# Kernel optimization log

Hardware: AMD Instinct MI355X
Metric: run time of the kernel (lower is better)

## Reference

```python
import math, functools
import jax, jax.numpy as jnp
from jax import lax
import numpy as np

D_MODEL = 2048
BATCH = 16
SEQ = 256
DEPTH = 2
DEC_BATCH = 8
DEC_SEQ = 1024
PAST_LEN = 512

GRID_W = 64
N_EVEN = (DEPTH + 1) // 2
N_ODD = DEPTH // 2
HEAD_DIM = 128
HA = 8
NOPE_DIM = 128
ROPE_DIM = 64
V_DIM = 128
QK_DIM = NOPE_DIM + ROPE_DIM
Q_LORA = 512
KV_LORA = 512
HB = 8
NA_KH = 8
NA_KW = 16
HC = 16
KVH_C = 4
GROUPS_C = HC // KVH_C
WINDOW = 128
WINDOW_BLOCK = 128
D_FF = 5632
N_MOD = 9
IN_EVEN = Q_LORA + KV_LORA + ROPE_DIM + 3 * HB * HEAD_DIM
MIX_EVEN = HA * V_DIM + HB * HEAD_DIM
IN_ODD = HC * HEAD_DIM + 2 * KVH_C * HEAD_DIM
MIX_ODD = HC * HEAD_DIM
ROPE_THETA = 10000.0
EPS = 1e-6
NEG_INF = -1e30
QBLOCK = 128


def rms_norm(x, g):
    xf = x.astype(jnp.float32)
    xf = xf * lax.rsqrt(jnp.mean(xf * xf, axis=-1, keepdims=True) + EPS)
    return (xf * g.astype(jnp.float32)).astype(x.dtype)


def modulate(x, g, shift, scale):
    return rms_norm(x, g) * (1 + scale) + shift


def modulation(cond, ada_w, ada_b):
    m = jax.nn.silu(cond) @ ada_w + ada_b
    return jnp.split(m[:, None, :], N_MOD, axis=-1)


def swiglu(h, w_in, w_out):
    gate, up = jnp.split(h @ w_in, 2, axis=-1)
    return (jax.nn.silu(gate) * up) @ w_out


def axial_rope(x):
    S, R = x.shape[1], x.shape[-1]
    half = R // 2
    nf = half // 2
    t = jnp.arange(S)
    inv_freq = ROPE_THETA ** (-jnp.arange(nf, dtype=jnp.float32) / nf)

    def rot(xa, pos):
        ang = pos.astype(jnp.float32)[:, None] * inv_freq[None, :]
        cos = jnp.cos(ang)[None, :, None, :]
        sin = jnp.sin(ang)[None, :, None, :]
        xa = xa.astype(jnp.float32)
        x1, x2 = xa[..., :nf], xa[..., nf:]
        return jnp.concatenate([x1 * cos - x2 * sin, x1 * sin + x2 * cos], axis=-1)

    out = jnp.concatenate([rot(x[..., :half], t // GRID_W), rot(x[..., half:], t % GRID_W)], axis=-1)
    return out.astype(x.dtype)


def rope_tail(x, n_rot):
    return jnp.concatenate([x[..., :-n_rot], axial_rope(x[..., -n_rot:])], axis=-1)


def blocked_attention(q, k, v, scale, sink=None):
    B, S = q.shape[:2]
    nq = S // QBLOCK
    qb = q.reshape(B, nq, QBLOCK, *q.shape[2:]).swapaxes(0, 1)

    def one(qblk):
        s = jnp.einsum('bqhgd,bthd->bhgqt', qblk, k).astype(jnp.float32) * scale
        if sink is not None:
            s_sink = jnp.broadcast_to(sink[None, :, :, None, None].astype(jnp.float32), s.shape[:-1] + (1,))
            s = jnp.concatenate([s, s_sink], axis=-1)
        p = jax.nn.softmax(s, axis=-1)
        if sink is not None:
            p = p[..., :-1]
        return jnp.einsum('bhgqt,bthd->bqhgd', p.astype(v.dtype), v)

    out = lax.map(one, qb)
    return out.swapaxes(0, 1).reshape(B, S, *out.shape[3:])


def neighborhood_attention(q, k, v, k_ctx, v_ctx, rpb):
    B, S, H, Dh = q.shape
    rows = S // GRID_W
    kh = min(NA_KH, rows)
    kw = NA_KW
    ncb = GRID_W // kw
    cbw = 2 * kw
    scale = 1.0 / math.sqrt(Dh)
    qg = q.reshape(B, rows, GRID_W, H, Dh)
    kg = k.reshape(B, rows, GRID_W, H, Dh)
    vg = v.reshape(B, rows, GRID_W, H, Dh)
    band_start = np.clip(np.arange(ncb) * kw - kw // 2, 0, GRID_W - cbw)
    key_col = band_start[:, None] + np.arange(cbw)[None, :]
    q_col = np.arange(ncb)[:, None] * kw + np.arange(kw)[None, :]
    win_start = np.clip(q_col - kw // 2, 0, GRID_W - kw)
    kc = key_col[:, None, :]
    col_valid = jnp.asarray((kc >= win_start[..., None]) & (kc < win_start[..., None] + kw))
    col_off = np.clip(kc - q_col[..., None], -(NA_KW - 1), NA_KW - 1) + (NA_KW - 1)
    col_bias = rpb[:, :, col_off]

    def one_row(r):
        rs = jnp.clip(r - kh // 2, 0, rows - kh)
        k_band = lax.dynamic_slice_in_dim(kg, rs, kh, axis=1)[:, :, key_col]
        v_band = lax.dynamic_slice_in_dim(vg, rs, kh, axis=1)[:, :, key_col]
        q_r = lax.dynamic_index_in_dim(qg, r, axis=1, keepdims=False).reshape(B, ncb, kw, H, Dh)
        s_loc = jnp.einsum('bjqhd,bajchd->bjqhac', q_r, k_band).astype(jnp.float32) * scale
        row_off = rs + jnp.arange(kh) - r + (NA_KH - 1)
        bias = col_bias[:, row_off].transpose(2, 3, 0, 1, 4).astype(jnp.float32)
        s_loc = jnp.where(col_valid[:, :, None, None, :], s_loc + bias, NEG_INF)
        s_loc = s_loc.reshape(B, ncb, kw, H, kh * cbw)
        s_ctx = jnp.einsum('bjqhd,blhd->bjqhl', q_r, k_ctx).astype(jnp.float32) * scale
        p = jax.nn.softmax(jnp.concatenate([s_loc, s_ctx], axis=-1), axis=-1).astype(v.dtype)
        p_loc = p[..., :kh * cbw].reshape(B, ncb, kw, H, kh, cbw)
        p_ctx = p[..., kh * cbw:]
        out = (jnp.einsum('bjqhac,bajchd->bjqhd', p_loc, v_band)
               + jnp.einsum('bjqhl,blhd->bjqhd', p_ctx, v_ctx))
        return out.reshape(B, GRID_W, H, Dh)

    out = lax.map(one_row, jnp.arange(rows))
    return out.transpose(1, 0, 2, 3, 4).reshape(B, S, H, Dh)


def windowed_attention(q, k, v, k_ctx, v_ctx, sink):
    B, S, KVH, G, Dh = q.shape
    wb = WINDOW_BLOCK
    nb = S // wb
    scale = 1.0 / math.sqrt(Dh)
    pad = ((0, 0), (wb, wb), (0, 0), (0, 0))
    kp = jnp.pad(k, pad).reshape(B, nb + 2, wb, KVH, Dh)
    vp = jnp.pad(v, pad).reshape(B, nb + 2, wb, KVH, Dh)
    k_band = jnp.concatenate([kp[:, :-2], kp[:, 1:-1], kp[:, 2:]], axis=2)
    v_band = jnp.concatenate([vp[:, :-2], vp[:, 1:-1], vp[:, 2:]], axis=2)
    qb = q.reshape(B, nb, wb, KVH, G, Dh)

    def one_block(args):
        qblk, kblk, vblk, n = args
        s_loc = jnp.einsum('bqhgd,bthd->bhgqt', qblk, kblk).astype(jnp.float32) * scale
        kabs = n * wb - wb + jnp.arange(3 * wb)
        qabs = n * wb + jnp.arange(wb)
        valid = (jnp.abs(qabs[:, None] - kabs[None, :]) <= WINDOW) & (kabs[None, :] >= 0) & (kabs[None, :] < S)
        s_loc = jnp.where(valid, s_loc, NEG_INF)
        s_ctx = jnp.einsum('bqhgd,blhd->bhgql', qblk, k_ctx).astype(jnp.float32) * scale
        s_sink = jnp.broadcast_to(sink[None, :, :, None, None].astype(jnp.float32), (B, KVH, G, wb, 1))
        p = jax.nn.softmax(jnp.concatenate([s_loc, s_ctx, s_sink], axis=-1), axis=-1).astype(v.dtype)
        return (jnp.einsum('bhgqt,bthd->bqhgd', p[..., :3 * wb], vblk)
                + jnp.einsum('bhgql,blhd->bqhgd', p[..., 3 * wb:-1], v_ctx))

    out = lax.map(one_block, (qb.swapaxes(0, 1), k_band.swapaxes(0, 1), v_band.swapaxes(0, 1), jnp.arange(nb)))
    return out.swapaxes(0, 1).reshape(B, S, KVH, G, Dh)


def even_projections(h, w_in, q_norm, w_q_up, kv_norm, mla_qk_norm, na_qk_norm):
    B, T, _ = h.shape
    i0 = Q_LORA
    i1 = i0 + KV_LORA
    i2 = i1 + ROPE_DIM
    i3 = i2 + HB * HEAD_DIM
    i4 = i3 + HB * HEAD_DIM
    cq, ckv, k_rope, qn, kn, vn = jnp.split(h @ w_in, [i0, i1, i2, i3, i4], axis=-1)
    q_mla = (rms_norm(cq, q_norm) @ w_q_up).reshape(B, T, HA, QK_DIM)
    q_mla = rms_norm(q_mla, mla_qk_norm[0])
    ckv = rms_norm(ckv, kv_norm)
    q_na = rms_norm(qn.reshape(B, T, HB, HEAD_DIM), na_qk_norm[0])
    k_na = rms_norm(kn.reshape(B, T, HB, HEAD_DIM), na_qk_norm[1])
    v_na = vn.reshape(B, T, HB, HEAD_DIM)
    return q_mla, ckv, k_rope, q_na, k_na, v_na


def mla_keys_values(ckv, k_rope, w_kv_up, k_norm):
    B, T, _ = ckv.shape
    kv = (ckv @ w_kv_up).reshape(B, T, HA, NOPE_DIM + V_DIM)
    k = jnp.concatenate([kv[..., :NOPE_DIM], jnp.broadcast_to(k_rope[:, :, None, :], (B, T, HA, ROPE_DIM))], axis=-1)
    return rms_norm(k, k_norm), kv[..., NOPE_DIM:]


def even_mixer_context(w_in, w_out, q_norm, w_q_up, kv_norm, w_kv_up, mla_qk_norm, na_qk_norm, h):
    B, T, _ = h.shape
    q_mla, ckv, k_rope, q_na, k_na, v_na = even_projections(h, w_in, q_norm, w_q_up, kv_norm, mla_qk_norm, na_qk_norm)
    k_mla, v_mla = mla_keys_values(ckv, k_rope, w_kv_up, mla_qk_norm[1])
    o_mla = blocked_attention(q_mla[:, :, :, None], k_mla, v_mla, 1.0 / math.sqrt(QK_DIM))
    o_na = blocked_attention(q_na[:, :, :, None], k_na, v_na, 1.0 / math.sqrt(HEAD_DIM))
    y = jnp.concatenate([o_mla.reshape(B, T, HA * V_DIM), o_na.reshape(B, T, HB * HEAD_DIM)], axis=-1) @ w_out
    return y, (ckv, k_rope, k_na, v_na)


def even_mixer_latent(cache_ckv, cache_krope, cache_k, cache_v, rpb, w_in, w_out, q_norm, w_q_up, kv_norm, w_kv_up,
                      mla_qk_norm, na_qk_norm, h):
    B, S, _ = h.shape
    q_mla, ckv, k_rope, q_na, k_na, v_na = even_projections(h, w_in, q_norm, w_q_up, kv_norm, mla_qk_norm, na_qk_norm)
    k_lat, v_lat = mla_keys_values(ckv, k_rope, w_kv_up, mla_qk_norm[1])
    q_mla = rope_tail(q_mla, ROPE_DIM)
    k_lat = rope_tail(k_lat, ROPE_DIM)
    k_ctx, v_ctx = mla_keys_values(cache_ckv, cache_krope, w_kv_up, mla_qk_norm[1])
    o_mla = blocked_attention(q_mla[:, :, :, None], jnp.concatenate([k_lat, k_ctx], axis=1),
                              jnp.concatenate([v_lat, v_ctx], axis=1), 1.0 / math.sqrt(QK_DIM))
    o_na = neighborhood_attention(q_na, k_na, v_na, cache_k, cache_v, rpb)
    y = jnp.concatenate([o_mla.reshape(B, S, HA * V_DIM), o_na.reshape(B, S, HB * HEAD_DIM)], axis=-1) @ w_out
    return y, ()


def odd_projections(h, w_in, qk_norm):
    B, T, _ = h.shape
    q, k, v = jnp.split(h @ w_in, [HC * HEAD_DIM, (HC + KVH_C) * HEAD_DIM], axis=-1)
    q = rms_norm(q.reshape(B, T, HC, HEAD_DIM), qk_norm[0])
    k = rms_norm(k.reshape(B, T, KVH_C, HEAD_DIM), qk_norm[1])
    return q, k, v.reshape(B, T, KVH_C, HEAD_DIM)


def odd_mixer_context(w_in, w_out, qk_norm, sink, h):
    B, T, _ = h.shape
    q, k, v = odd_projections(h, w_in, qk_norm)
    o = blocked_attention(q.reshape(B, T, KVH_C, GROUPS_C, HEAD_DIM), k, v, 1.0 / math.sqrt(HEAD_DIM),
                          sink=sink.reshape(KVH_C, GROUPS_C))
    return o.reshape(B, T, MIX_ODD) @ w_out, (k, v)


def odd_mixer_latent(cache_k, cache_v, w_in, w_out, qk_norm, sink, h):
    B, S, _ = h.shape
    q, k, v = odd_projections(h, w_in, qk_norm)
    q = axial_rope(q)
    k = axial_rope(k)
    o = windowed_attention(q.reshape(B, S, KVH_C, GROUPS_C, HEAD_DIM), k, v, cache_k, cache_v,
                           sink.reshape(KVH_C, GROUPS_C))
    return o.reshape(B, S, MIX_ODD) @ w_out, ()


# ... rest of the reference not shown
```

## Files before the change

### kernel.hip

```cpp
#include <hip/hip_runtime.h>
#include <cstdio>
#include <cstdint>

#ifndef MK_ONE_LAUNCH
#define MK_ONE_LAUNCH 1
#endif

#define COMMA ,
#define GAS __attribute__((address_space(1)))
#define LAS __attribute__((address_space(3)))
typedef unsigned short bf16_t;
typedef short bf16x8 __attribute__((ext_vector_type(8)));
typedef float f32x4 __attribute__((ext_vector_type(4)));
typedef float f32x16 __attribute__((ext_vector_type(16)));
typedef unsigned u32x4 __attribute__((ext_vector_type(4)));
typedef unsigned u32x2 __attribute__((ext_vector_type(2)));

namespace pg8 {
constexpr int BM = 256, BK = 64, HALF = 128, HTB = HALF * BK * 2, STAGE_BYTES = 8 * HTB, NXCD = 8, WGM = 8;
__host__ __device__ __forceinline__ int lds_byte(int r, int c) { const int st = (r >> 4) * 2 + (c >> 5), rr = r & 15, cc = c & 31, ob = rr * 64 + cc * 2; return st * 1024 + (ob ^ (((ob >> 9) & 1) << 5)); }
__host__ __device__ __forceinline__ void stage_rc(int b, int& R, int& C) { const int st = b / 1024, sb = b % 1024, swz = sb ^ (((sb >> 9) & 1) << 5); R = (st >> 1) * 16 + swz / 64; C = (st & 1) * 32 + (swz % 64) / 2; }
__host__ __device__ __forceinline__ int perm32(int rho) { const int n = rho >> 4, i = rho & 15; return 8 * (i >> 2) + 4 * n + (i & 3); }
struct Unit { int pm, pn, kt0, nkt, part; };
struct Gemm { const bf16_t* A; const bf16_t* Bt; int M, N, K; };
// ... 158 lines not shown
    if constexpr (Sched::S > 1) {
    constexpr int NG = 8 / Sched::S;
    const int tid = threadIdx.x, wid = __builtin_amdgcn_readfirstlane(tid >> 6), lane = tid & 63, wr = wid >> 2, wc = wid & 3, fr = lane & 15, fq = lane >> 4;
    for (int b = blockIdx.x; b < Sched::rem * Sched::S; b += Sched::G) {
        const int r = b % Sched::rem, q = b / Sched::rem;
        const Unit u = Sched::unit_of(Sched::nfull + r, 0, Sched::nt, -1);
        f32x4 v[NG][2][2];
#pragma unroll
        for (int gi = 0; gi < NG; ++gi)
#pragma unroll
            for (int bj = 0; bj < 2; ++bj)
#pragma unroll
                for (int n = 0; n < 2; ++n) v[gi][bj][n] = (f32x4){0.f, 0.f, 0.f, 0.f};
#pragma unroll
        for (int gi = 0; gi < NG; ++gi) { const int g = q * NG + gi, ai = g >> 2, m = g & 3;
#pragma unroll
            for (int p = 0; p < Sched::S; ++p) {
                const bf16_t* sp = (const bf16_t*)slab + (size_t)(r + p * Sched::rem) * 65536 + (size_t)tid * 8;
#pragma unroll
                for (int bj = 0; bj < 2; ++bj) { const u32x4 w = *(const u32x4*)(sp + (size_t)(((ai * 2 + bj) * 4 + m) * 4096));
                    v[gi][bj][0] += (f32x4){__builtin_bit_cast(float, w.x << 16), __builtin_bit_cast(float, w.x & 0xffff0000u), __builtin_bit_cast(float, w.y << 16), __builtin_bit_cast(float, w.y & 0xffff0000u)};
                    v[gi][bj][1] += (f32x4){__builtin_bit_cast(float, w.z << 16), __builtin_bit_cast(float, w.z & 0xffff0000u), __builtin_bit_cast(float, w.w << 16), __builtin_bit_cast(float, w.w & 0xffff0000u)}; } } }
        const auto cx = E.begin(u, wr, wc, fr, fq);
#pragma unroll
        for (int gi = 0; gi < NG; ++gi) { const int g = q * NG + gi; E.rows(cx, v[gi], u, g >> 2, g & 3, wr, wc, fr, fq); }
    }
    }
}
}

constexpr int DM = 2048, NTOK = 12288, NCTX = 4096, DFF = 5632, NFF2 = 11264;
constexpr int IN_EVEN = 4160, IN_EVEN_P = 4096, IN_ODD = 3072;
constexpr int NMOD = 18432;
constexpr float EPS = 1e-6f;
constexpr float LOG2E = 1.4426950408889634f;

constexpr size_t O_X = 0, O_CKV = 25165824, O_KROPE = 27262976, O_NAK = 27525120, O_NAV = 31719424, O_GK = 35913728, O_GV = 38010880, O_END = 40108032;

constexpr size_t MiB = 1u << 20;
constexpr size_t WS_CTL = 0;
constexpr size_t WS_MODS = 2 * MiB;
constexpr size_t CTL_ZERO_BYTES = 4 * MiB;
constexpr size_t WS_WFI = 4 * MiB;
constexpr size_t WS_WFO = WS_WFI + 176 * MiB;
constexpr size_t WS_WEI = WS_WFO + 88 * MiB;
constexpr size_t WS_WQU = WS_WEI + 17 * MiB;
constexpr size_t WS_WKU = WS_WQU + 2 * MiB;
constexpr size_t WS_WEO = WS_WKU + 2 * MiB;
constexpr size_t WS_WOI = WS_WEO + 8 * MiB;
constexpr size_t WS_WOO = WS_WOI + 12 * MiB;
constexpr size_t WS_H = WS_WOO + 8 * MiB;
constexpr size_t WS_ACT = WS_H + 48 * MiB;
constexpr size_t WS_P = WS_ACT + 132 * MiB;
constexpr size_t WS_QM = WS_P + 204 * MiB;
constexpr size_t WS_CQN = WS_QM + 72 * MiB;
constexpr size_t WS_CKVA = WS_CQN + 12 * MiB;
constexpr size_t WS_QA = WS_CKVA + 16 * MiB;
constexpr size_t WS_QNA = WS_QA + 48 * MiB;
constexpr size_t WS_KM_CTX = WS_QNA + 24 * MiB;
constexpr size_t WS_KM_LAT = WS_KM_CTX + 12 * MiB;
constexpr size_t WS_KM_CAC = WS_KM_LAT + 24 * MiB;
constexpr size_t WS_VM_CTX = WS_KM_CAC + 12 * MiB;
constexpr size_t WS_VM_LAT = WS_VM_CTX + 8 * MiB;
constexpr size_t WS_VM_CAC = WS_VM_LAT + 16 * MiB;
constexpr size_t WS_KN_CTX = WS_VM_CAC + 8 * MiB;
constexpr size_t WS_KN_LAT = WS_KN_CTX + 8 * MiB;
constexpr size_t WS_KN_CAC = WS_KN_LAT + 16 * MiB;
constexpr size_t WS_VN_CTX = WS_KN_CAC + 8 * MiB;
constexpr size_t WS_VN_LAT = WS_VN_CTX + 8 * MiB;
constexpr size_t WS_VN_CAC = WS_VN_LAT + 16 * MiB;
constexpr size_t WS_KG_CTX = WS_VN_CAC + 8 * MiB;
constexpr size_t WS_KG_LAT = WS_KG_CTX + 4 * MiB;
constexpr size_t WS_KG_CAC = WS_KG_LAT + 8 * MiB;
constexpr size_t WS_VG_CTX = WS_KG_CAC + 4 * MiB;
constexpr size_t WS_VG_LAT = WS_VG_CTX + 4 * MiB;
constexpr size_t WS_VG_CAC = WS_VG_LAT + 8 * MiB;
constexpr size_t WS_O = WS_VG_CAC + 4 * MiB;
constexpr size_t WS_KROPE = WS_O + 48 * MiB;
constexpr size_t WS_END = WS_KROPE + 4 * MiB;
constexpr int CW_BAR = 4096;

constexpr int RING_BYTES = 131072;
constexpr int LDSCTL_OFF = RING_BYTES;
constexpr int LDS_BYTES = 147456;

__device__ __forceinline__ unsigned f2bf(float f) { unsigned u = __builtin_bit_cast(unsigned, f); return (u + 0x7fffu + ((u >> 16) & 1u)) >> 16; }
__device__ __forceinline__ unsigned pk2(float lo, float hi) { return pg8::cvt_pk_bf16(lo, hi); }
__device__ __forceinline__ float wave_sum(float v) {
#pragma unroll
    for (int o = 1; o < 64; o <<= 1) v += __shfl_xor(v, o);
    return v;
}
__device__ __forceinline__ float fast_exp2(float x) { return __builtin_amdgcn_exp2f(x); }
__device__ __forceinline__ float fast_rcp(float x) { return __builtin_amdgcn_rcpf(x); }
__device__ __forceinline__ float silu_f(float g) { return g * fast_rcp(1.0f + fast_exp2(-g * LOG2E)); }
__device__ __forceinline__ float sin_rev(float rev) { return __builtin_amdgcn_sinf(rev); }
__device__ __forceinline__ float cos_rev(float rev) { return __builtin_amdgcn_cosf(rev); }

#define XB_TMO      128
#define XB_XCNT(j)  (256  + 64 * (j))
#define XB_XSUB(j)  (1280 + 64 * (j))
#define XB_XGEN(j)  (2304 + 64 * (j))
#define XB_TOP      3328
#define XB_TOPGEN   3392
#define XCD_BAR_WORDS 3456
#define XB_SPIN_CAP (1u << 18)
// ... 165 lines not shown
        __syncthreads();
    }
}

__device__ __forceinline__ void p0_cacheK_item(const float* src, int H, bf16_t* dstbase, int item, int lane) {
    const int t32 = item & 15, bh = item >> 4, b = bh / H, h = bh % H;
    bf16_t* dst = dstbase + (size_t)bh * (512 * 128);
#pragma unroll
    for (int it = 0; it < 8; ++it) { const int idx = it * 64 + lane, kl = idx >> 4, c8 = idx & 15, key = t32 * 32 + kl;
        const float* s = src + ((size_t)(b * 512 + key) * H + h) * 128 + c8 * 8;
        const f32x4 a = *(const f32x4*)s, bb = *(const f32x4*)(s + 4);
        u32x4 w; w.x = pk2(a[0], a[1]); w.y = pk2(a[2], a[3]); w.z = pk2(bb[0], bb[1]); w.w = pk2(bb[2], bb[3]);
        *(u32x4*)(dst + k_chunk_off(128, key, c8)) = w; }
}
__device__ __forceinline__ void p0_cacheV_item(const float* src, int H, bf16_t* dstbase, int item, int lane) {
    const int t32 = item & 15, bh = item >> 4, b = bh / H, h = bh % H;
    vt_tile_write(src + ((size_t)(b * 512 + t32 * 32) * H + h) * 128, (size_t)H * 128, dstbase + (size_t)bh * (512 * 128) + (size_t)t32 * 4096, lane);
}

__device__ __forceinline__ void phase_prologue(Frame& F) {
    phase_mods(F);
    LAS float* scr = (LAS float*)(F.lds + F.wave * 16384);
    constexpr int I_FI = 32 * 352, I_FO = 88 * 64, I_EI = 32 * 130, I_QU = 8 * 48, I_KU = 8 * 64, I_EO = 32 * 64, I_OI = 32 * 96, I_OO = 32 * 64;
    constexpr int I_PAD = 0, I_CKV = 1024, I_NK = 1024, I_NV = 1024, I_GK = 512, I_GV = 512;
    constexpr int NITEMS = 4 * I_FI + 4 * I_FO + I_EI + I_QU + I_KU + I_EO + I_OI + I_OO + I_PAD + I_CKV + I_NK + I_NV + I_GK + I_GV;
    unsigned char* ws = F.ws;
    for (int it = F.gw; it < NITEMS; it += F.NGW) {
        int r = it;
        if (r < 4 * I_FI) { const int m = r / I_FI; p0_transpose_item(F.a->in[IN_FFI] + (size_t)m * DM * NFF2, DM, NFF2, (bf16_t*)(ws + WS_WFI) + (size_t)m * NFF2 * DM, 1, scr, r % I_FI, F.lane); continue; } r -= 4 * I_FI;
        if (r < 4 * I_FO) { const int m = r / I_FO; p0_transpose_item(F.a->in[IN_FFO] + (size_t)m * DFF * DM, DFF, DM, (bf16_t*)(ws + WS_WFO) + (size_t)m * DM * DFF, 0, scr, r % I_FO, F.lane); continue; } r -= 4 * I_FO;
        if (r < I_EI) { p0_transpose_item(F.a->in[IN_EWI], DM, IN_EVEN, (bf16_t*)(ws + WS_WEI), 2, scr, r, F.lane); continue; } r -= I_EI;
        if (r < I_QU) { p0_transpose_item(F.a->in[IN_WQUP], 512, 1536, (bf16_t*)(ws + WS_WQU), 0, scr, r, F.lane); continue; } r -= I_QU;
        if (r < I_KU) { p0_transpose_item(F.a->in[IN_WKVUP], 512, 2048, (bf16_t*)(ws + WS_WKU), 0, scr, r, F.lane); continue; } r -= I_KU;
        if (r < I_EO) { p0_transpose_item(F.a->in[IN_EWO], DM, DM, (bf16_t*)(ws + WS_WEO), 0, scr, r, F.lane); continue; } r -= I_EO;
        if (r < I_OI) { p0_transpose_item(F.a->in[IN_OWI], DM, IN_ODD, (bf16_t*)(ws + WS_WOI), 0, scr, r, F.lane); continue; } r -= I_OI;
        if (r < I_OO) { p0_transpose_item(F.a->in[IN_OWO], DM, DM, (bf16_t*)(ws + WS_WOO), 0, scr, r, F.lane); continue; } r -= I_OO;
        if (r < I_PAD) { u32x4* p = (u32x4*)((bf16_t*)(ws + WS_WEI) + (size_t)(IN_EVEN + r) * DM); const u32x4 z = {0u, 0u, 0u, 0u};
#pragma unroll
            for (int j = 0; j < 4; ++j) p[j * 64 + F.lane] = z; continue; } r -= I_PAD;
        if (r < I_CKV) {
#pragma unroll
            for (int j = 0; j < 4; ++j) { const int row = 4 * r + j; const float* s = F.a->in[IN_C_CKV] + (size_t)row * 512 + 8 * F.lane;
                const f32x4 a = *(const f32x4*)s, b = *(const f32x4*)(s + 4);
                u32x4 w; w.x = pk2(a[0], a[1]); w.y = pk2(a[2], a[3]); w.z = pk2(b[0], b[1]); w.w = pk2(b[2], b[3]);
                *(u32x4*)((bf16_t*)(ws + WS_CKVA) + (size_t)(NTOK + row) * 512 + 8 * F.lane) = w; }
            continue; } r -= I_CKV;
        if (r < I_NK) { p0_cacheK_item(F.a->in[IN_C_NAK], 8, (bf16_t*)(ws + WS_KN_CAC), r, F.lane); continue; } r -= I_NK;
        if (r < I_NV) { p0_cacheV_item(F.a->in[IN_C_NAV], 8, (bf16_t*)(ws + WS_VN_CAC), r, F.lane); continue; } r -= I_NV;
        if (r < I_GK) { p0_cacheK_item(F.a->in[IN_C_GK], 4, (bf16_t*)(ws + WS_KG_CAC), r, F.lane); continue; } r -= I_GK;
        p0_cacheV_item(F.a->in[IN_C_GV], 4, (bf16_t*)(ws + WS_VG_CAC), r, F.lane);
    }
}

__device__ __forceinline__ const float* x_in_row(Frame& F, int t) { return t < NCTX ? F.a->in[IN_XP] + (size_t)t * DM : F.a->in[IN_XS] + (size_t)(t - NCTX) * DM; }
__device__ __forceinline__ void phase_norm(Frame& F, bool from_input, int layer, int sub) {
    const float* g = F.a->in[IN_NORMG] + (size_t)(layer * 3 + sub) * DM;
    bf16_t* H = (bf16_t*)(F.ws + WS_H);
    const int lane = opaque_v(F.lane);
    for (int t = F.gw; t < NTOK; t += F.NGW) {
        const float* xr = from_input ? x_in_row(F, t) : F.out + (size_t)t * DM;
        const float* md = (const float*)(F.ws + WS_MODS) + ((size_t)layer * 9 + tok_mb(t)) * NMOD + (size_t)(3 * sub) * DM;
        f32x4 v[8]; float ss = 0.f;
#pragma unroll
        for (int j = 0; j < 8; ++j) { v[j] = *(const f32x4*)(xr + 256 * j + 4 * lane); ss += (v[j][0] * v[j][0] + v[j][1] * v[j][1]) + (v[j][2] * v[j][2] + v[j][3] * v[j][3]); }
        const float rstd = __builtin_amdgcn_rsqf(wave_sum(ss) * (1.0f / DM) + EPS);
#pragma unroll
        for (int j = 0; j < 8; ++j) { const int c = 256 * j + 4 * lane;
            const f32x4 gg = *(const f32x4*)(g + c), sh = *(const f32x4*)(md + c), sc = *(const f32x4*)(md + DM + c);
            const f32x4 y = (v[j] * rstd * gg) * (sc + 1.0f) + sh;
            u32x2 w; w.x = pk2(y[0], y[1]); w.y = pk2(y[2], y[3]);
            *(u32x2*)(H + (size_t)t * DM + c) = w; }
    }
}

struct EpiSwiGLU {
    static constexpr bool PERM = true;
    bf16_t* O;
    struct Ctx { int row0, col0; };
    __device__ __forceinline__ Ctx begin(const pg8::Unit& u, int wr, int wc, int fr, int fq) const { return Ctx{u.pm * 256 + wr * 64 + fr, u.pn * 128 + wc * 32 + 8 * fq}; }
    __device__ __forceinline__ void rows(const Ctx& c, const f32x4 (&v)[2][2], const pg8::Unit&, int ai, int m, int, int, int, int) const {
        float r[8];
#pragma unroll
        for (int n = 0; n < 2; ++n)
#pragma unroll
            for (int j = 0; j < 4; ++j) r[4 * n + j] = silu_f(v[0][n][j]) * v[1][n][j];
        u32x4 w; w.x = pk2(r[0], r[1]); w.y = pk2(r[2], r[3]); w.z = pk2(r[4], r[5]); w.w = pk2(r[6], r[7]);
        *(u32x4*)(O + (size_t)(c.row0 + ai * 128 + m * 16) * DFF + c.col0) = w;
    }
};
struct EpiResid {
    static constexpr bool PERM = false;
    const float* xp; const float* xs; bool from_input; float* out; const float* gate_base; float coef;
    struct Ctx { const float* xin; f32x4 gv[2][2]; int row0, col0; };
    __device__ __forceinline__ Ctx begin(const pg8::Unit& u, int wr, int wc, int fr, int fq) const {
        Ctx c; const int rowt = u.pm * 256; c.row0 = rowt + wr * 64 + fr; c.col0 = u.pn * 256 + wc * 32 + 4 * fq;
        const float* gt = gate_base + (size_t)tok_mb(rowt) * NMOD;
        c.xin = from_input ? (rowt < NCTX ? xp : xs - (size_t)NCTX * DM) : out;
#pragma unroll
        for (int bj = 0; bj < 2; ++bj)
#pragma unroll
            for (int n = 0; n < 2; ++n) c.gv[bj][n] = *(const f32x4*)(gt + c.col0 + bj * 128 + n * 16) * coef;
        return c;
    }
    __device__ __forceinline__ void rows(const Ctx& c, const f32x4 (&v)[2][2], const pg8::Unit&, int ai, int m, int, int, int, int) const {
        const size_t off = (size_t)(c.row0 + ai * 128 + m * 16) * DM + c.col0;
#pragma unroll
        for (int bj = 0; bj < 2; ++bj)
#pragma unroll
            for (int n = 0; n < 2; ++n) { const f32x4 xv = *(const f32x4*)(c.xin + off + bj * 128 + n * 16);
                *(f32x4*)(out + off + bj * 128 + n * 16) = xv + c.gv[bj][n] * v[bj][n]; }
        asm volatile("" ::: "memory");
    }
};
struct EpiBf16 {
    static constexpr bool PERM = true;
    bf16_t* C; int ldc;
    struct Ctx { int row0, col0; };
    __device__ __forceinline__ Ctx begin(const pg8::Unit& u, int wr, int wc, int fr, int fq) const { return Ctx{u.pm * 256 + wr * 64 + fr, u.pn * 256 + wc * 32 + 8 * fq}; }
    __device__ __forceinline__ void rows(const Ctx& c, const f32x4 (&v)[2][2], const pg8::Unit&, int ai, int m, int, int, int, int) const {
        bf16_t* rowp = C + (size_t)(c.row0 + ai * 128 + m * 16) * ldc + c.col0;
#pragma unroll
        for (int bj = 0; bj < 2; ++bj) { u32x4 w; w.x = pk2(v[bj][0][0], v[bj][0][1]); w.y = pk2(v[bj][0][2], v[bj][0][3]); w.z = pk2(v[bj][1][0], v[bj][1][1]); w.w = pk2(v[bj][1][2], v[bj][1][3]);
            *(u32x4*)(rowp + bj * 128) = w; }
    }
};
struct EpiF32 {
    static constexpr bool PERM = false;
    float* C; int ldc;
    struct Ctx { int row0, col0; };
    __device__ __forceinline__ Ctx begin(const pg8::Unit& u, int wr, int wc, int fr, int fq) const { return Ctx{u.pm * 256 + wr * 64 + fr, u.pn * 256 + wc * 32 + 4 * fq}; }
    __device__ __forceinline__ void rows(const Ctx& c, const f32x4 (&v)[2][2], const pg8::Unit&, int ai, int m, int, int, int, int) const {
        float* rowp = C + (size_t)(c.row0 + ai * 128 + m * 16) * ldc + c.col0;
#pragma unroll
        for (int bj = 0; bj < 2; ++bj)
#pragma unroll
            for (int n = 0; n < 2; ++n) *(f32x4*)(rowp + bj * 128 + n * 16) = v[bj][n];
    }
};

__device__ __forceinline__ void load8(const float* p, float (&v)[8]) { const f32x4 a = *(const f32x4*)p, b = *(const f32x4*)(p + 4); v[0] = a[0]; v[1] = a[1]; v[2] = a[2]; v[3] = a[3]; v[4] = b[0]; v[5] = b[1]; v[6] = b[2]; v[7] = b[3]; }
__device__ __forceinline__ void load8h(const bf16_t* p, float (&v)[8]) { const u32x4 w = *(const u32x4*)p;
    v[0] = __builtin_bit_cast(float, w.x << 16); v[1] = __builtin_bit_cast(float, w.x & 0xffff0000u); v[2] = __builtin_bit_cast(float, w.y << 16); v[3] = __builtin_bit_cast(float, w.y & 0xffff0000u);
    v[4] = __builtin_bit_cast(float, w.z << 16); v[5] = __builtin_bit_cast(float, w.z & 0xffff0000u); v[6] = __builtin_bit_cast(float, w.w << 16); v[7] = __builtin_bit_cast(float, w.w & 0xffff0000u); }
__device__ __forceinline__ u32x4 pack8(const float (&v)[8]) { u32x4 w; w.x = pk2(v[0], v[1]); w.y = pk2(v[2], v[3]); w.z = pk2(v[4], v[5]); w.w = pk2(v[6], v[7]); return w; }
__device__ __forceinline__ void store8f(float* p, const float (&v)[8]) { *(f32x4*)p = (f32x4){v[0], v[1], v[2], v[3]}; *(f32x4*)(p + 4) = (f32x4){v[4], v[5], v[6], v[7]}; }
template <int W> __device__ __forceinline__ float group_sum(float v) {
#pragma unroll
    for (int o = 1; o < W; o <<= 1) v += __shfl_xor(v, o);
    return v;
}

__device__ __forceinline__ void phase_post1_even(Frame& F) {
    const bf16_t* P = (const bf16_t*)(F.ws + WS_P);
    const float* qn_g = F.a->in[IN_QNORM]; const float* kvn_g = F.a->in[IN_KVNORM]; const float* naq_g = F.a->in[IN_NAQK]; const float* nak_g = F.a->in[IN_NAQK] + 128;
    bf16_t* CQN = (bf16_t*)(F.ws + WS_CQN); bf16_t* CKVA = (bf16_t*)(F.ws + WS_CKVA); bf16_t* QNA = (bf16_t*)(F.ws + WS_QNA);
    constexpr int NVT_CTX = 16 * 8 * 8, NVT_LAT = 8 * 8 * 32, NKR = NTOK / 16;
    for (int it = F.gw; it < NKR; it += F.NGW) {
        const int t0 = it * 16, lane = F.lane, lr = lane & 15, lq = lane >> 4;
        const bf16_t* ap = (const bf16_t*)(F.ws + WS_H) + (size_t)(t0 + lr) * DM + 8 * lq;
        const bf16_t* bp = (const bf16_t*)(F.ws + WS_WEI) + (size_t)(4096 + lr) * DM + 8 * lq;
        f32x4 acc[4];
#pragma unroll
        for (int j = 0; j < 4; ++j) acc[j] = (f32x4){0.f, 0.f, 0.f, 0.f};
#pragma unroll 8
        for (int kk = 0; kk < 64; ++kk) {
            const bf16x8 af = *(const bf16x8*)(ap + kk * 32);
#pragma unroll
            for (int j = 0; j < 4; ++j) { const bf16x8 bf = *(const bf16x8*)(bp + (size_t)j * 16 * DM + kk * 32); acc[j] = __builtin_amdgcn_mfma_f32_16x16x32_bf16(af, bf, acc[j], 0, 0, 0); }
        }
        float* kr = (float*)(F.ws + WS_KROPE);
#pragma unroll
        for (int j = 0; j < 4; ++j)
#pragma unroll
            for (int r = 0; r < 4; ++r) { const int t = t0 + 4 * lq + r, c = 16 * j + lr; kr[(size_t)t * 64 + c] = acc[j][r]; if (t < NCTX) F.out[O_KROPE + (size_t)t * 64 + c] = acc[j][r]; }
    }
    for (int it = F.gw; it < NTOK + NVT_CTX + NVT_LAT; it += F.NGW) {
        if (it < NTOK) {
            const int t = it, lane = F.lane; const bf16_t* pr = P + (size_t)t * IN_EVEN_P; const bool ctx = t < NCTX;
            float v[8], g[8];
            load8h(pr + 8 * lane, v); float ss = 0.f;
#pragma unroll
            for (int i = 0; i < 8; ++i) ss += v[i] * v[i];
            float rstd = __builtin_amdgcn_rsqf(wave_sum(ss) * (1.0f / 512) + EPS);
            load8(qn_g + 8 * lane, g);
#pragma unroll
            for (int i = 0; i < 8; ++i) v[i] = v[i] * rstd * g[i];
            *(u32x4*)(CQN + (size_t)t * 512 + 8 * lane) = pack8(v);
            load8h(pr + 512 + 8 * lane, v); ss = 0.f;
#pragma unroll
            for (int i = 0; i < 8; ++i) ss += v[i] * v[i];
            rstd = __builtin_amdgcn_rsqf(wave_sum(ss) * (1.0f / 512) + EPS);
            load8(kvn_g + 8 * lane, g);
#pragma unroll
            for (int i = 0; i < 8; ++i) v[i] = v[i] * rstd * g[i];
            if (ctx) store8f(F.out + O_CKV + (size_t)t * 512 + 8 * lane, v);
            *(u32x4*)(CKVA + (size_t)t * 512 + 8 * lane) = pack8(v);
// ... 355 lines not shown
    asm volatile("s_waitcnt vmcnt(0) lgkmcnt(0)" ::: "memory"); __syncthreads();
}
__device__ __forceinline__ void phase_attn_odd(Frame& F) {
    bf16_t* O = (bf16_t*)(F.ws + WS_O); const bf16_t* QA = (const bf16_t*)(F.ws + WS_QA);
    const int wave = F.wave, lane = F.lane, tid = F.tid;
    WgUnit G; WvUnit U; U.has_sink = 1; U.qcol0 = 0; U.qpitch = 2048; U.scale = 0.08838834764831845f;
    const int vcu = (F.G % 8 == 0) ? ((int)blockIdx.x % 8) * (F.G / 8) + (int)blockIdx.x / 8 : (int)blockIdx.x;
    const float* sink = F.a->in[IN_SINK];
    for (int u = vcu; u < 512; u += F.G) { const int bk = u >> 4, q64 = u & 15, b = bk >> 2, kvh = bk & 3, g = wave >> 1, hq = kvh * 4 + g, qs = q64 * 64 + (wave & 1) * 32, t0 = NCTX + b * 1024 + qs;
        U.qb = QA; U.qoff = (unsigned)(t0 * 2048 + hq * 128); U.ob = O; U.ooff = (unsigned)(t0 * DM + hq * 128); U.qpos = qs; U.sink = sink[hq];
        G.kc = (const bf16_t*)(F.ws + WS_KG_CAC) + (size_t)bk * (512 * 128); G.vc = (const bf16_t*)(F.ws + WS_VG_CAC) + (size_t)bk * (512 * 128); G.nctx = 8;
        G.kl = (const bf16_t*)(F.ws + WS_KG_LAT) + (size_t)bk * (1024 * 128); G.vl = (const bf16_t*)(F.ws + WS_VG_LAT) + (size_t)bk * (1024 * 128);
        G.t_lo = q64 - 2 < 0 ? 0 : q64 - 2; G.t_hi = (q64 + 2 > 15 ? 15 : q64 + 2) + 1; U.w_lo = G.t_lo; U.w_hi = G.t_hi;
        attn_wg_unit<128, 1>(F.lds, G, U, nullptr, tid, wave, lane); }
    G.nctx = 0; G.kc = nullptr; G.vc = nullptr; G.t_lo = 0; G.t_hi = 4; U.w_lo = 0; U.w_hi = 4;
    for (int u = vcu; u < 256; u += F.G) { const int bk = u >> 2, q64 = u & 3, b = bk >> 2, kvh = bk & 3, g = wave >> 1, hq = kvh * 4 + g, qs = q64 * 64 + (wave & 1) * 32, t0 = b * 256 + qs;
        U.qb = QA; U.qoff = (unsigned)(t0 * 2048 + hq * 128); U.ob = O; U.ooff = (unsigned)(t0 * DM + hq * 128); U.qpos = 0; U.sink = sink[hq];
        G.kl = (const bf16_t*)(F.ws + WS_KG_CTX) + (size_t)bk * (256 * 128); G.vl = (const bf16_t*)(F.ws + WS_VG_CTX) + (size_t)bk * (256 * 128);
        attn_wg_unit<128, 0>(F.lds, G, U, nullptr, tid, wave, lane); }
    asm volatile("s_waitcnt vmcnt(0) lgkmcnt(0)" ::: "memory"); __syncthreads();
}

constexpr int N_PHASES = 36;
__global__ void __launch_bounds__(512, 2) fwd_kernel(Args args) {
    extern __shared__ __attribute__((aligned(16))) unsigned char lds_raw[];
    Frame F;
    F.lds = (LAS unsigned char*)lds_raw;
    F.tid = threadIdx.x; F.lane = F.tid & 63; F.wave = __builtin_amdgcn_readfirstlane(F.tid >> 6);
    F.G = gridDim.x; F.gw = blockIdx.x * 8 + F.wave; F.NGW = F.G * 8;
    F.a = &args; F.out = args.out; F.ws = args.ws;
    volatile LAS unsigned* MISC = (volatile LAS unsigned*)(F.lds + LDSCTL_OFF);
    for (int u = F.tid; u < (LDS_BYTES - LDSCTL_OFF) / 4; u += 512) ((LAS unsigned*)(F.lds + LDSCTL_OFF))[u] = 0u;
    __syncthreads();
    unsigned* ctl = (unsigned*)(F.ws + WS_CTL);
    const int lo = args.ph_lo, hi = args.ph_hi;
    const bool multi = (hi - lo) > 1;
    XcdBarrier bar; bar.bar = ctl + CW_BAR; bar.x = 0; bar.st = nullptr;
    if (multi) bar = xcd_barrier_post(ctl + CW_BAR, MISC + 8);
#define IN(k) (lo <= (k) && (k) < hi)
    int ph = 0;
#define PHASE(...) do { if (IN(ph)) { __VA_ARGS__ } if (IN(ph) && IN(ph + 1)) xcd_barrier(bar); ++ph; } while (0)
    const float* mods = (const float*)(F.ws + WS_MODS);
    bf16_t* H = (bf16_t*)(F.ws + WS_H); bf16_t* ACT = (bf16_t*)(F.ws + WS_ACT); float* P = (float*)(F.ws + WS_P); bf16_t* OB = (bf16_t*)(F.ws + WS_O);
    LAS unsigned char* ring = F.lds;
    const int cid = (int)blockIdx.x;
#define GEMM2(EPI_T, EDEF, A_, B_, M_, N_, K_, SLAB) \
    PHASE( pg8::Gemm g{(A_), (B_), (M_), (N_), (K_)}; typedef pg8::SplitOrder<(M_), (N_), (K_), true> SO; SO S; S.init(cid); EDEF; pg8::gemm_phase<EPI_T, SO, true, true>(ring, g, S, E, (SLAB)); ); \
    PHASE( typedef pg8::SplitOrder<(M_), (N_), (K_), true> SO; EDEF; pg8::gemm_fixup<EPI_T, SO>(E, (SLAB)); )
#define GEMM1(EPI_T, EDEF, A_, B_, M_, N_, K_) \
    PHASE( pg8::Gemm g{(A_), (B_), (M_), (N_), (K_)}; typedef pg8::SplitOrder<(M_), (N_), (K_), false> SO; SO S; S.init(cid); EDEF; pg8::gemm_phase<EPI_T, SO, true, true>(ring, g, S, E, nullptr); )
#define W_FI(layer, f) ((const bf16_t*)(F.ws + WS_WFI) + (size_t)((layer) * 2 + (f)) * NFF2 * DM)
#define W_FO(layer, f) ((const bf16_t*)(F.ws + WS_WFO) + (size_t)((layer) * 2 + (f)) * DM * DFF)
#define E_SWIGLU EpiSwiGLU E{ACT}
#define E_RESID(layer, gidx, coef, from_in) EpiResid E{F.a->in[IN_XP], F.a->in[IN_XS], (from_in), F.out, mods + (size_t)(layer) * 9 * NMOD + (size_t)(gidx) * DM, (coef)}
#define FFN(layer, f, from_in) \
    GEMM2(EpiSwiGLU, E_SWIGLU, H, W_FI(layer, f), NTOK, NFF2, DM, P); \
    GEMM2(EpiResid, E_RESID(layer, (f) ? 8 : 2, 0.5f, from_in), ACT, W_FO(layer, f), NTOK, DM, DFF, P)

    PHASE( phase_prologue(F); );
    PHASE( phase_norm(F, true, 0, 0); );
    FFN(0, 0, true);
    PHASE( phase_norm(F, false, 0, 1); );
    GEMM1(EpiBf16, EpiBf16 E{(bf16_t*)P COMMA IN_EVEN_P}, H, (const bf16_t*)(F.ws + WS_WEI), NTOK, IN_EVEN_P, DM);
    PHASE( phase_post1_even(F); );
    PHASE( { pg8::Gemm g{(const bf16_t*)(F.ws + WS_CQN), (const bf16_t*)(F.ws + WS_WQU), NTOK, 1536, 512}; typedef pg8::SplitOrder<NTOK, 1536, 512, false> SO; SO S; S.init(cid);
             EpiBf16 E{(bf16_t*)(F.ws + WS_QM), 1536}; pg8::gemm_phase<EpiBf16, SO, true, true>(ring, g, S, E, nullptr); }
           { pg8::Gemm g{(const bf16_t*)(F.ws + WS_CKVA), (const bf16_t*)(F.ws + WS_WKU), 16384, 2048, 512}; typedef pg8::SplitOrder<16384, 2048, 512, false> SO; SO S; S.init(cid);
             EpiBf16 E{(bf16_t*)(F.ws + WS_ACT), 2048}; pg8::gemm_phase<EpiBf16, SO, true, true>(ring, g, S, E, nullptr); } );
    PHASE( phase_post2_even(F); );
    PHASE( phase_attn_even<0>(F, (bf16_t*)(F.ws + WS_O)); );
    GEMM2(EpiResid, E_RESID(0, 5, 1.0f, false), OB, (const bf16_t*)(F.ws + WS_WEO), NTOK, DM, DM, P);
    PHASE( phase_norm(F, false, 0, 2); );
    FFN(0, 1, false);
    PHASE( phase_norm(F, false, 1, 0); );
    FFN(1, 0, false);
    PHASE( phase_norm(F, false, 1, 1); );
    GEMM2(EpiBf16, EpiBf16 E{(bf16_t*)P COMMA IN_ODD}, H, (const bf16_t*)(F.ws + WS_WOI), NTOK, IN_ODD, DM, (float*)(F.ws + WS_ACT));
    PHASE( phase_post_odd(F); );
    PHASE( phase_attn_odd(F); );
    GEMM2(EpiResid, E_RESID(1, 5, 1.0f, false), OB, (const bf16_t*)(F.ws + WS_WOO), NTOK, DM, DM, P);
    PHASE( phase_norm(F, false, 1, 2); );
    FFN(1, 1, false);
#undef IN
}

extern "C" void kernel_launch(void* const* d_in, const int* in_sizes, int n_in, void* d_out, int out_size, void* d_ws, size_t ws_size, hipStream_t stream) {
    static int grid = 0;
    if (grid == 0) {
        if (n_in != 28 || (size_t)out_size != O_END || ws_size < WS_END) { fprintf(stderr, "kernel_launch: unexpected shapes (n_in %d, out %d, ws %zu; need ws >= %zu); nothing launched\n", n_in, out_size, ws_size, (size_t)WS_END); grid = -1; return; }
        int dev = 0, cus = 0, per_cu = 0;
        if (hipGetDevice(&dev) != hipSuccess || hipDeviceGetAttribute(&cus, hipDeviceAttributeMultiprocessorCount, dev) != hipSuccess) { grid = -1; return; }
        if (hipFuncSetAttribute((const void*)fwd_kernel, hipFuncAttributeMaxDynamicSharedMemorySize, LDS_BYTES) != hipSuccess) { fprintf(stderr, "kernel_launch: hipFuncSetAttribute failed\n"); grid = -1; return; }
        if (hipOccupancyMaxActiveBlocksPerMultiprocessor(&per_cu, (const void*)fwd_kernel, 512, LDS_BYTES) != hipSuccess || per_cu < 1) { fprintf(stderr, "kernel_launch: occupancy query says %d blocks per CU\n", per_cu); }
        (void)hipGetLastError();
        if (cus < pg8::GRID) { fprintf(stderr, "kernel_launch: %d CUs < %d workgroups: not resident; nothing launched\n", cus, pg8::GRID); grid = -1; return; }
        grid = pg8::GRID;
    }
    if (grid < 0) return;
    if (hipMemsetAsync((char*)d_ws + WS_CTL, 0, CTL_ZERO_BYTES, stream) != hipSuccess) return;
    Args a{};
    for (int i = 0; i < 28; ++i) a.in[i] = (const float*)d_in[i];
    a.out = (float*)d_out; a.ws = (unsigned char*)d_ws;
#if MK_ONE_LAUNCH
    a.ph_lo = 0; a.ph_hi = N_PHASES;
    hipLaunchKernelGGL(fwd_kernel, dim3(grid), dim3(512), LDS_BYTES, stream, a);
#else
    for (int p = 0; p < N_PHASES; ++p) { a.ph_lo = p; a.ph_hi = p + 1; hipLaunchKernelGGL(fwd_kernel, dim3(grid), dim3(512), LDS_BYTES, stream, a); }
#endif
}
```

Before: 4.452 ms.

## Keep intermediate residual stream in bf16 scratch instead of fp32 output

Intermediate residual-stream updates now go to a bf16 buffer in workspace instead of the fp32 output. Only the final FFN epilogue writes fp32, and the first reads fp32 input. The norm and residual epilogues are widened to 8-element vectors, and the residual epilogue switches to the permuted layout. This halves residual-stream traffic across the norm and GEMM epilogues, at the cost of rounding the residual stream to bf16 between sub-layers, which loses accuracy.

```diff
diff --git a/kernel.hip b/kernel.hip
--- a/kernel.hip
+++ b/kernel.hip
@@ -234,6 +234,7 @@
 constexpr size_t WS_H = WS_WOO + 8 * MiB;
 constexpr size_t WS_ACT = WS_H + 48 * MiB;
 constexpr size_t WS_P = WS_ACT + 132 * MiB;
+constexpr size_t WS_XB = WS_P + 128 * MiB;
 constexpr size_t WS_QM = WS_P + 204 * MiB;
 constexpr size_t WS_CQN = WS_QM + 72 * MiB;
 constexpr size_t WS_CKVA = WS_CQN + 12 * MiB;
@@ -505,24 +506,37 @@
     }
 }
 
+__device__ __forceinline__ void load8(const float* p, float (&v)[8]) { const f32x4 a = *(const f32x4*)p, b = *(const f32x4*)(p + 4); v[0] = a[0]; v[1] = a[1]; v[2] = a[2]; v[3] = a[3]; v[4] = b[0]; v[5] = b[1]; v[6] = b[2]; v[7] = b[3]; }
+__device__ __forceinline__ void load8h(const bf16_t* p, float (&v)[8]) { const u32x4 w = *(const u32x4*)p;
+    v[0] = __builtin_bit_cast(float, w.x << 16); v[1] = __builtin_bit_cast(float, w.x & 0xffff0000u); v[2] = __builtin_bit_cast(float, w.y << 16); v[3] = __builtin_bit_cast(float, w.y & 0xffff0000u);
+    v[4] = __builtin_bit_cast(float, w.z << 16); v[5] = __builtin_bit_cast(float, w.z & 0xffff0000u); v[6] = __builtin_bit_cast(float, w.w << 16); v[7] = __builtin_bit_cast(float, w.w & 0xffff0000u); }
+
 __device__ __forceinline__ const float* x_in_row(Frame& F, int t) { return t < NCTX ? F.a->in[IN_XP] + (size_t)t * DM : F.a->in[IN_XS] + (size_t)(t - NCTX) * DM; }
 __device__ __forceinline__ void phase_norm(Frame& F, bool from_input, int layer, int sub) {
     const float* g = F.a->in[IN_NORMG] + (size_t)(layer * 3 + sub) * DM;
     bf16_t* H = (bf16_t*)(F.ws + WS_H);
+    const bf16_t* XB = (const bf16_t*)(F.ws + WS_XB);
     const int lane = opaque_v(F.lane);
     for (int t = F.gw; t < NTOK; t += F.NGW) {
-        const float* xr = from_input ? x_in_row(F, t) : F.out + (size_t)t * DM;
         const float* md = (const float*)(F.ws + WS_MODS) + ((size_t)layer * 9 + tok_mb(t)) * NMOD + (size_t)(3 * sub) * DM;
-        f32x4 v[8]; float ss = 0.f;
-#pragma unroll
-        for (int j = 0; j < 8; ++j) { v[j] = *(const f32x4*)(xr + 256 * j + 4 * lane); ss += (v[j][0] * v[j][0] + v[j][1] * v[j][1]) + (v[j][2] * v[j][2] + v[j][3] * v[j][3]); }
+        float v[4][8]; float ss = 0.f;
+        if (from_input) { const float* xr = x_in_row(F, t);
+#pragma unroll
+            for (int j = 0; j < 4; ++j) load8(xr + 512 * j + 8 * lane, v[j]);
+        } else { const bf16_t* xr = XB + (size_t)t * DM;
+#pragma unroll
+            for (int j = 0; j < 4; ++j) load8h(xr + 512 * j + 8 * lane, v[j]);
+        }
+#pragma unroll
+        for (int j = 0; j < 4; ++j) ss += ((v[j][0] * v[j][0] + v[j][1] * v[j][1]) + (v[j][2] * v[j][2] + v[j][3] * v[j][3])) + ((v[j][4] * v[j][4] + v[j][5] * v[j][5]) + (v[j][6] * v[j][6] + v[j][7] * v[j][7]));
         const float rstd = __builtin_amdgcn_rsqf(wave_sum(ss) * (1.0f / DM) + EPS);
 #pragma unroll
-        for (int j = 0; j < 8; ++j) { const int c = 256 * j + 4 * lane;
-            const f32x4 gg = *(const f32x4*)(g + c), sh = *(const f32x4*)(md + c), sc = *(const f32x4*)(md + DM + c);
-            const f32x4 y = (v[j] * rstd * gg) * (sc + 1.0f) + sh;
-            u32x2 w; w.x = pk2(y[0], y[1]); w.y = pk2(y[2], y[3]);
-            *(u32x2*)(H + (size_t)t * DM + c) = w; }
+        for (int j = 0; j < 4; ++j) { const int c = 512 * j + 8 * lane;
+            float gg[8], sh[8], sc[8], y[8]; load8(g + c, gg); load8(md + c, sh); load8(md + DM + c, sc);
+#pragma unroll
+            for (int e = 0; e < 8; ++e) y[e] = (v[j][e] * rstd * gg[e]) * (sc[e] + 1.0f) + sh[e];
+            u32x4 w; w.x = pk2(y[0], y[1]); w.y = pk2(y[2], y[3]); w.z = pk2(y[4], y[5]); w.w = pk2(y[6], y[7]);
+            *(u32x4*)(H + (size_t)t * DM + c) = w; }
     }
 }
 
@@ -541,30 +555,40 @@
         *(u32x4*)(O + (size_t)(c.row0 + ai * 128 + m * 16) * DFF + c.col0) = w;
     }
 };
+template <bool INF, bool OUTF>
 struct EpiResid {
-    static constexpr bool PERM = false;
-    const float* xp; const float* xs; bool from_input; float* out; const float* gate_base; float coef;
+    static constexpr bool PERM = true;
+    const float* xp; const float* xs; bf16_t* xb; float* out; const float* gate_base; float coef;
     struct Ctx { const float* xin; f32x4 gv[2][2]; int row0, col0; };
     __device__ __forceinline__ Ctx begin(const pg8::Unit& u, int wr, int wc, int fr, int fq) const {
-        Ctx c; const int rowt = u.pm * 256; c.row0 = rowt + wr * 64 + fr; c.col0 = u.pn * 256 + wc * 32 + 4 * fq;
+        Ctx c; const int rowt = u.pm * 256; c.row0 = rowt + wr * 64 + fr; c.col0 = u.pn * 256 + wc * 32 + 8 * fq;
         const float* gt = gate_base + (size_t)tok_mb(rowt) * NMOD;
-        c.xin = from_input ? (rowt < NCTX ? xp : xs - (size_t)NCTX * DM) : out;
+        c.xin = rowt < NCTX ? xp : xs - (size_t)NCTX * DM;
 #pragma unroll
         for (int bj = 0; bj < 2; ++bj)
 #pragma unroll
-            for (int n = 0; n < 2; ++n) c.gv[bj][n] = *(const f32x4*)(gt + c.col0 + bj * 128 + n * 16) * coef;
+            for (int n = 0; n < 2; ++n) c.gv[bj][n] = *(const f32x4*)(gt + c.col0 + bj * 128 + n * 4) * coef;
         return c;
     }
     __device__ __forceinline__ void rows(const Ctx& c, const f32x4 (&v)[2][2], const pg8::Unit&, int ai, int m, int, int, int, int) const {
         const size_t off = (size_t)(c.row0 + ai * 128 + m * 16) * DM + c.col0;
-#pragma unroll
-        for (int bj = 0; bj < 2; ++bj)
-#pragma unroll
-            for (int n = 0; n < 2; ++n) { const f32x4 xv = *(const f32x4*)(c.xin + off + bj * 128 + n * 16);
-                *(f32x4*)(out + off + bj * 128 + n * 16) = xv + c.gv[bj][n] * v[bj][n]; }
+        f32x4 x[2][2];
+#pragma unroll
+        for (int bj = 0; bj < 2; ++bj) {
+            if constexpr (INF) { x[bj][0] = *(const f32x4*)(c.xin + off + bj * 128); x[bj][1] = *(const f32x4*)(c.xin + off + bj * 128 + 4); }
+            else { const u32x4 w = *(const u32x4*)(xb + off + bj * 128);
+                x[bj][0] = (f32x4){__builtin_bit_cast(float, w.x << 16), __builtin_bit_cast(float, w.x & 0xffff0000u), __builtin_bit_cast(float, w.y << 16), __builtin_bit_cast(float, w.y & 0xffff0000u)};
+                x[bj][1] = (f32x4){__builtin_bit_cast(float, w.z << 16), __builtin_bit_cast(float, w.z & 0xffff0000u), __builtin_bit_cast(float, w.w << 16), __builtin_bit_cast(float, w.w & 0xffff0000u)}; }
+        }
+#pragma unroll
+        for (int bj = 0; bj < 2; ++bj) { const f32x4 r0 = x[bj][0] + c.gv[bj][0] * v[bj][0], r1 = x[bj][1] + c.gv[bj][1] * v[bj][1];
+            if constexpr (OUTF) { *(f32x4*)(out + off + bj * 128) = r0; *(f32x4*)(out + off + bj * 128 + 4) = r1; }
+            else { u32x4 w; w.x = pk2(r0[0], r0[1]); w.y = pk2(r0[2], r0[3]); w.z = pk2(r1[0], r1[1]); w.w = pk2(r1[2], r1[3]); *(u32x4*)(xb + off + bj * 128) = w; }
+        }
         asm volatile("" ::: "memory");
     }
 };
+typedef EpiResid<true, false> ResidIn; typedef EpiResid<false, false> ResidMid; typedef EpiResid<false, true> ResidOut;
 struct EpiBf16 {
     static constexpr bool PERM = true;
     bf16_t* C; int ldc;
@@ -591,10 +615,6 @@
     }
 };
 
-__device__ __forceinline__ void load8(const float* p, float (&v)[8]) { const f32x4 a = *(const f32x4*)p, b = *(const f32x4*)(p + 4); v[0] = a[0]; v[1] = a[1]; v[2] = a[2]; v[3] = a[3]; v[4] = b[0]; v[5] = b[1]; v[6] = b[2]; v[7] = b[3]; }
-__device__ __forceinline__ void load8h(const bf16_t* p, float (&v)[8]) { const u32x4 w = *(const u32x4*)p;
-    v[0] = __builtin_bit_cast(float, w.x << 16); v[1] = __builtin_bit_cast(float, w.x & 0xffff0000u); v[2] = __builtin_bit_cast(float, w.y << 16); v[3] = __builtin_bit_cast(float, w.y & 0xffff0000u);
-    v[4] = __builtin_bit_cast(float, w.z << 16); v[5] = __builtin_bit_cast(float, w.z & 0xffff0000u); v[6] = __builtin_bit_cast(float, w.w << 16); v[7] = __builtin_bit_cast(float, w.w & 0xffff0000u); }
 __device__ __forceinline__ u32x4 pack8(const float (&v)[8]) { u32x4 w; w.x = pk2(v[0], v[1]); w.y = pk2(v[2], v[3]); w.z = pk2(v[4], v[5]); w.w = pk2(v[6], v[7]); return w; }
 __device__ __forceinline__ void store8f(float* p, const float (&v)[8]) { *(f32x4*)p = (f32x4){v[0], v[1], v[2], v[3]}; *(f32x4*)(p + 4) = (f32x4){v[4], v[5], v[6], v[7]}; }
 template <int W> __device__ __forceinline__ float group_sum(float v) {
@@ -1056,14 +1076,14 @@
 #define W_FI(layer, f) ((const bf16_t*)(F.ws + WS_WFI) + (size_t)((layer) * 2 + (f)) * NFF2 * DM)
 #define W_FO(layer, f) ((const bf16_t*)(F.ws + WS_WFO) + (size_t)((layer) * 2 + (f)) * DM * DFF)
 #define E_SWIGLU EpiSwiGLU E{ACT}
-#define E_RESID(layer, gidx, coef, from_in) EpiResid E{F.a->in[IN_XP], F.a->in[IN_XS], (from_in), F.out, mods + (size_t)(layer) * 9 * NMOD + (size_t)(gidx) * DM, (coef)}
-#define FFN(layer, f, from_in) \
+#define E_RESID(RT, layer, gidx, coef) RT E{F.a->in[IN_XP], F.a->in[IN_XS], (bf16_t*)(F.ws + WS_XB), F.out, mods + (size_t)(layer) * 9 * NMOD + (size_t)(gidx) * DM, (coef)}
+#define FFN(layer, f, RT) \
     GEMM2(EpiSwiGLU, E_SWIGLU, H, W_FI(layer, f), NTOK, NFF2, DM, P); \
-    GEMM2(EpiResid, E_RESID(layer, (f) ? 8 : 2, 0.5f, from_in), ACT, W_FO(layer, f), NTOK, DM, DFF, P)
+    GEMM2(RT, E_RESID(RT, layer, (f) ? 8 : 2, 0.5f), ACT, W_FO(layer, f), NTOK, DM, DFF, P)
 
     PHASE( phase_prologue(F); );
     PHASE( phase_norm(F, true, 0, 0); );
-    FFN(0, 0, true);
+    FFN(0, 0, ResidIn);
     PHASE( phase_norm(F, false, 0, 1); );
     GEMM1(EpiBf16, EpiBf16 E{(bf16_t*)P COMMA IN_EVEN_P}, H, (const bf16_t*)(F.ws + WS_WEI), NTOK, IN_EVEN_P, DM);
     PHASE( phase_post1_even(F); );
@@ -1073,18 +1093,18 @@
              EpiBf16 E{(bf16_t*)(F.ws + WS_ACT), 2048}; pg8::gemm_phase<EpiBf16, SO, true, true>(ring, g, S, E, nullptr); } );
     PHASE( phase_post2_even(F); );
     PHASE( phase_attn_even<0>(F, (bf16_t*)(F.ws + WS_O)); );
-    GEMM2(EpiResid, E_RESID(0, 5, 1.0f, false), OB, (const bf16_t*)(F.ws + WS_WEO), NTOK, DM, DM, P);
+    GEMM2(ResidMid, E_RESID(ResidMid, 0, 5, 1.0f), OB, (const bf16_t*)(F.ws + WS_WEO), NTOK, DM, DM, P);
     PHASE( phase_norm(F, false, 0, 2); );
-    FFN(0, 1, false);
+    FFN(0, 1, ResidMid);
     PHASE( phase_norm(F, false, 1, 0); );
-    FFN(1, 0, false);
+    FFN(1, 0, ResidMid);
     PHASE( phase_norm(F, false, 1, 1); );
     GEMM2(EpiBf16, EpiBf16 E{(bf16_t*)P COMMA IN_ODD}, H, (const bf16_t*)(F.ws + WS_WOI), NTOK, IN_ODD, DM, (float*)(F.ws + WS_ACT));
     PHASE( phase_post_odd(F); );
     PHASE( phase_attn_odd(F); );
-    GEMM2(EpiResid, E_RESID(1, 5, 1.0f, false), OB, (const bf16_t*)(F.ws + WS_WOO), NTOK, DM, DM, P);
+    GEMM2(ResidMid, E_RESID(ResidMid, 1, 5, 1.0f), OB, (const bf16_t*)(F.ws + WS_WOO), NTOK, DM, DM, P);
     PHASE( phase_norm(F, false, 1, 2); );
-    FFN(1, 1, false);
+    FFN(1, 1, ResidOut);
 #undef IN
 }
 
```

New measurement: 4.377 ms. About the same (-1.7%).
